# Optimization experiments

Measured on AMD Instinct MI355X. Metric: run time of the kernel, lower is better.

The kernel has to match this reference:

```python
"""Hybrid bidirectional encoder trunk: DEPTH interleaved layers (even layers use multi-head latent attention, odd layers use windowed GQA with ALiBi and sink logits). Every layer also cross-attends into 256 memory tokens and applies a SiLU gate path before one output projection.

Inputs:
  x_prompt (BATCH, SEQ, D_MODEL), x_sample (DEC_BATCH, DEC_SEQ, D_MODEL)
  mem_prompt (BATCH, 256, D_MODEL), mem_sample (DEC_BATCH, 256, D_MODEL)
  weights shared by both request groups.
Outputs: (y_prompt (BATCH, SEQ, D_MODEL), y_sample (DEC_BATCH, DEC_SEQ, D_MODEL)).
"""
import jax, jax.numpy as jnp
from jax import lax

D_MODEL = 1024
BATCH = 8
SEQ = 4096
DEPTH = 2
DEC_BATCH = 4
DEC_SEQ = 4096

N_MEM = 256
MEM_HEADS = 4
MEM_HEAD_DIM = 128
MEM_WIDTH = MEM_HEADS * MEM_HEAD_DIM

MLA_HEADS = 8
MLA_Q_RANK = 384
MLA_KV_RANK = 256
MLA_NOPE = 128
MLA_ROPE = 64
MLA_V = 128
MLA_QK = MLA_NOPE + MLA_ROPE
ROPE_THETA = 10000.0

SWA_HEADS = 16
SWA_KV_HEADS = 2
SWA_HEAD_DIM = 64
SWA_GROUP = SWA_HEADS // SWA_KV_HEADS
WINDOW = 128
BLOCK = 128

MIX_WIDTH = 1024
BRANCH_WIDTH = MIX_WIDTH + MEM_WIDTH
EPS = 1e-6
NEG = -1e30

N_A = (DEPTH + 1) // 2
N_B = DEPTH // 2

IN_A = MLA_Q_RANK + MLA_KV_RANK + MLA_ROPE + MEM_WIDTH + BRANCH_WIDTH
SPLIT_A = (MLA_Q_RANK, MLA_Q_RANK + MLA_KV_RANK, MLA_Q_RANK + MLA_KV_RANK + MLA_ROPE,
           MLA_Q_RANK + MLA_KV_RANK + MLA_ROPE + MEM_WIDTH)
SWA_Q_W = SWA_HEADS * SWA_HEAD_DIM
SWA_KV_W = SWA_KV_HEADS * SWA_HEAD_DIM
IN_B = SWA_Q_W + 2 * SWA_KV_W + MEM_WIDTH + BRANCH_WIDTH
SPLIT_B = (SWA_Q_W, SWA_Q_W + SWA_KV_W, SWA_Q_W + 2 * SWA_KV_W, SWA_Q_W + 2 * SWA_KV_W + MEM_WIDTH)


def rmsnorm(x, g):
    x32 = x.astype(jnp.float32)
    y = x32 * lax.rsqrt(jnp.mean(x32 * x32, axis=-1, keepdims=True) + EPS)
    return (y * g.astype(jnp.float32)).astype(x.dtype)


def rope_tables(seq):
    inv = 1.0 / (ROPE_THETA ** (jnp.arange(0, MLA_ROPE, 2, dtype=jnp.float32) / MLA_ROPE))
    ang = jnp.arange(seq, dtype=jnp.float32)[:, None] * inv[None, :]
    return jnp.cos(ang), jnp.sin(ang)


def apply_rope(x, cos, sin):
    half = x.shape[-1] // 2
    x1, x2 = x[..., :half], x[..., half:]
    c = cos.astype(x.dtype)
    s = sin.astype(x.dtype)
    return jnp.concatenate([x1 * c - x2 * s, x2 * c + x1 * s], axis=-1)


def alibi_slopes(n):
    return 2.0 ** (-8.0 * jnp.arange(1, n + 1, dtype=jnp.float32) / n)


def mla_mixer(c_q, c_kv, k_r, q_a_norm, w_q_b, kv_a_norm, w_kv_b, q_norm, k_norm):
    B, S, _ = c_q.shape
    q = (rmsnorm(c_q, q_a_norm) @ w_q_b).reshape(B, S, MLA_HEADS, MLA_QK)
    kv = (rmsnorm(c_kv, kv_a_norm) @ w_kv_b).reshape(B, S, MLA_HEADS, MLA_NOPE + MLA_V)
    k_nope, v = kv[..., :MLA_NOPE], kv[..., MLA_NOPE:]
    k = jnp.concatenate([k_nope, jnp.broadcast_to(k_r[:, :, None, :], (B, S, MLA_HEADS, MLA_ROPE))], axis=-1)
    q = rmsnorm(q, q_norm)
    k = rmsnorm(k, k_norm)
    cos, sin = rope_tables(S)
    cos, sin = cos[None, :, None, :], sin[None, :, None, :]
    q = jnp.concatenate([q[..., :MLA_NOPE], apply_rope(q[..., MLA_NOPE:], cos, sin)], axis=-1)
    k = jnp.concatenate([k[..., :MLA_NOPE], apply_rope(k[..., MLA_NOPE:], cos, sin)], axis=-1)
    nq = S // BLOCK
    qb = q.reshape(B, nq, BLOCK, MLA_HEADS, MLA_QK).transpose(1, 0, 2, 3, 4)
    scale = MLA_QK ** -0.5

    def attend(q_blk):
        s = jnp.einsum('bqhd,bkhd->bhqk', q_blk, k).astype(jnp.float32) * scale
        p = jax.nn.softmax(s, axis=-1).astype(v.dtype)
        return jnp.einsum('bhqk,bkhd->bqhd', p, v)

    o = lax.map(attend, qb)
    return o.transpose(1, 0, 2, 3, 4).reshape(B, S, MLA_HEADS * MLA_V)


def swa_mixer(q, k, v, q_norm, k_norm, sink):
    B, S, _ = q.shape
    q = rmsnorm(q.reshape(B, S, SWA_HEADS, SWA_HEAD_DIM), q_norm)
    k = rmsnorm(k.reshape(B, S, SWA_KV_HEADS, SWA_HEAD_DIM), k_norm)
    v = v.reshape(B, S, SWA_KV_HEADS, SWA_HEAD_DIM)
    nq = S // BLOCK
    pad = ((0, 0), (BLOCK, BLOCK), (0, 0), (0, 0))
    kp = jnp.pad(k, pad)
    vp = jnp.pad(v, pad)
    qb = q.reshape(B, nq, BLOCK, SWA_KV_HEADS, SWA_GROUP, SWA_HEAD_DIM).transpose(1, 0, 2, 3, 4, 5)
    slopes = alibi_slopes(SWA_HEADS).reshape(SWA_KV_HEADS, SWA_GROUP)[None, :, :, None, None]
    sink_l = sink.astype(jnp.float32).reshape(SWA_KV_HEADS, SWA_GROUP)[None, :, :, None, None]
    rel = jnp.arange(3 * BLOCK)[None, :] - BLOCK - jnp.arange(BLOCK)[:, None]
    dist = jnp.abs(rel).astype(jnp.float32)
    in_window = jnp.abs(rel) <= WINDOW
    scale = SWA_HEAD_DIM ** -0.5

    def attend(args):
        i, q_blk = args
        start = i * BLOCK
        k_blk = lax.dynamic_slice_in_dim(kp, start, 3 * BLOCK, axis=1)
        v_blk = lax.dynamic_slice_in_dim(vp, start, 3 * BLOCK, axis=1)
        key_pos = start - BLOCK + jnp.arange(3 * BLOCK)
        valid = in_window & ((key_pos >= 0) & (key_pos < S))[None, :]
        s = jnp.einsum('bqkgd,bjkd->bkgqj', q_blk, k_blk).astype(jnp.float32) * scale
        s = jnp.where(valid, s - slopes * dist, NEG)
        sk = jnp.broadcast_to(sink_l, s.shape[:-1] + (1,))
        p = jax.nn.softmax(jnp.concatenate([s, sk], axis=-1), axis=-1)[..., :-1]
        return jnp.einsum('bkgqj,bjkd->bqkgd', p.astype(v_blk.dtype), v_blk)

    o = lax.map(attend, (jnp.arange(nq), qb))
    return o.transpose(1, 0, 2, 3, 4, 5).reshape(B, S, SWA_Q_W)


def memory_attention(q, mem, mem_norm, w_mem_kv, q_norm, k_norm):
    B, S, _ = q.shape
    q = rmsnorm(q.reshape(B, S, MEM_HEADS, MEM_HEAD_DIM), q_norm)
    kv = rmsnorm(mem, mem_norm) @ w_mem_kv
    k = rmsnorm(kv[..., :MEM_WIDTH].reshape(B, N_MEM, MEM_HEADS, MEM_HEAD_DIM), k_norm)
    v = kv[..., MEM_WIDTH:].reshape(B, N_MEM, MEM_HEADS, MEM_HEAD_DIM)
    s = jnp.einsum('bshd,bnhd->bhsn', q, k).astype(jnp.float32) * (MEM_HEAD_DIM ** -0.5)
    p = jax.nn.softmax(s, axis=-1).astype(v.dtype)
    return jnp.einsum('bhsn,bnhd->bshd', p, v).reshape(B, S, MEM_WIDTH)


def trunk(x, mem, p):
    for i in range(DEPTH):
        h = rmsnorm(x, p['norm_in'][i])
        j = i // 2
        if i % 2 == 0:
            z = h @ p['a_w_in'][j]
            c_q, c_kv, k_r, q_mem, gate = jnp.split(z, SPLIT_A, axis=-1)
            mix = mla_mixer(c_q, c_kv, k_r, p['a_q_a_norm'][j], p['a_w_q_b'][j],
                            p['a_kv_a_norm'][j], p['a_w_kv_b'][j], p['a_q_norm'][j], p['a_k_norm'][j])
        else:
            z = h @ p['b_w_in'][j]
            q, k, v, q_mem, gate = jnp.split(z, SPLIT_B, axis=-1)
            mix = swa_mixer(q, k, v, p['b_q_norm'][j], p['b_k_norm'][j], p['b_sink'][j])
        mem_o = memory_attention(q_mem, mem, p['mem_norm'][i], p['w_mem_kv'][i],
                                 p['mem_q_norm'][i], p['mem_k_norm'][i])
        branch = jnp.concatenate([mix, mem_o], axis=-1) * jax.nn.silu(gate)
        x = x + branch @ p['w_out'][i]
    return x


def setup_inputs(seed: int = 0) -> dict:
    key = jax.random.key(seed)
    ks = jax.random.split(key, 24)
    f32 = jnp.float32

    def nrm(k, shape, scale):
        return jax.random.normal(k, shape, f32) * scale

    def gain(k, shape):
        return 1.0 + 0.02 * jax.random.normal(k, shape, f32)

    return {
        'x_prompt': nrm(ks[0], (BATCH, SEQ, D_MODEL), 1.0),
        'x_sample': nrm(ks[1], (DEC_BATCH, DEC_SEQ, D_MODEL), 1.0),
        'mem_prompt': nrm(ks[2], (BATCH, N_MEM, D_MODEL), 1.0),
        'mem_sample': nrm(ks[3], (DEC_BATCH, N_MEM, D_MODEL), 1.0),
        'norm_in': gain(ks[4], (DEPTH, D_MODEL)),
        'w_out': nrm(ks[5], (DEPTH, BRANCH_WIDTH, D_MODEL), BRANCH_WIDTH ** -0.5),
        'mem_norm': gain(ks[6], (DEPTH, D_MODEL)),
        'w_mem_kv': nrm(ks[7], (DEPTH, D_MODEL, 2 * MEM_WIDTH), D_MODEL ** -0.5),
        'mem_q_norm': gain(ks[8], (DEPTH, MEM_HEAD_DIM)),
        'mem_k_norm': gain(ks[9], (DEPTH, MEM_HEAD_DIM)),
        'a_w_in': nrm(ks[10], (N_A, D_MODEL, IN_A), D_MODEL ** -0.5),
        'a_q_a_norm': gain(ks[11], (N_A, MLA_Q_RANK)),
        'a_w_q_b': nrm(ks[12], (N_A, MLA_Q_RANK, MLA_HEADS * MLA_QK), MLA_Q_RANK ** -0.5),
        'a_kv_a_norm': gain(ks[13], (N_A, MLA_KV_RANK)),
        'a_w_kv_b': nrm(ks[14], (N_A, MLA_KV_RANK, MLA_HEADS * (MLA_NOPE + MLA_V)), MLA_KV_RANK ** -0.5),
        'a_q_norm': gain(ks[15], (N_A, MLA_QK)),
        'a_k_norm': gain(ks[16], (N_A, MLA_QK)),
        'b_w_in': nrm(ks[17], (N_B, D_MODEL, IN_B), D_MODEL ** -0.5),
        'b_q_norm': gain(ks[18], (N_B, SWA_HEAD_DIM)),
        'b_k_norm': gain(ks[19], (N_B, SWA_HEAD_DIM)),
        'b_sink': nrm(ks[20], (N_B, SWA_HEADS), 0.5),
    }


def reference(x_prompt, x_sample, mem_prompt, mem_sample, norm_in, w_out, mem_norm, w_mem_kv,
              mem_q_norm, mem_k_norm, a_w_in, a_q_a_norm, a_w_q_b, a_kv_a_norm, a_w_kv_b,
              a_q_norm, a_k_norm, b_w_in, b_q_norm, b_k_norm, b_sink):
    p = {
        'norm_in': norm_in, 'w_out': w_out, 'mem_norm': mem_norm, 'w_mem_kv': w_mem_kv,
        'mem_q_norm': mem_q_norm, 'mem_k_norm': mem_k_norm,
        'a_w_in': a_w_in, 'a_q_a_norm': a_q_a_norm, 'a_w_q_b': a_w_q_b, 'a_kv_a_norm': a_kv_a_norm,
        'a_w_kv_b': a_w_kv_b, 'a_q_norm': a_q_norm, 'a_k_norm': a_k_norm,
        'b_w_in': b_w_in, 'b_q_norm': b_q_norm, 'b_k_norm': b_k_norm, 'b_sink': b_sink,
    }
    y_prompt = trunk(x_prompt, mem_prompt, p)
    y_sample = trunk(x_sample, mem_sample, p)
    return (y_prompt, y_sample)
```

## Files before the change

kernel.hip:

```cpp
#include <hip/hip_runtime.h>
#include <hip/hip_bf16.h>
#include <hip/hip_cooperative_groups.h>
#include <cstdio>
#include <cstdint>
namespace cg = cooperative_groups;

#ifndef MK_COOP
#define MK_COOP 1
#endif

using bf16   = __hip_bfloat16;
using bf16x8 = __attribute__((ext_vector_type(8))) short;
using s16x4  = __attribute__((ext_vector_type(4))) short;
using f32x16 = __attribute__((ext_vector_type(16))) float;
using f32x4  = __attribute__((ext_vector_type(4))) float;
using u32x4  = __attribute__((ext_vector_type(4))) unsigned;
using u32x2  = __attribute__((ext_vector_type(2))) unsigned;
using bf2_t  = __attribute__((ext_vector_type(2))) __bf16;
#define DEVI __device__ __forceinline__
typedef const __attribute__((address_space(4))) float* cfloat_p;
#define SBAR() __builtin_amdgcn_sched_barrier(0)
#define LAUNDER_TID(tid) int tid = threadIdx.x; asm volatile("" : "+v"(tid))
#define LAUNDER_PTR(ptr) asm volatile("" : "+s"(ptr))

constexpr int NTOK = 49152, SEQ = 4096, NPROMPT_TOK = 32768;
constexpr int NMEMROW = 3072, NPROMPT_MEM = 2048;
constexpr float EPS = 1e-6f;
constexpr float LOG2E = 1.4426950408889634f;

constexpr size_t MiB = 1ull << 20;
constexpr size_t WA_BYTES = 2816ull * 1024 * 2, WB_BYTES = 3328ull * 1024 * 2, WO_BYTES = 1024ull * 1536 * 2, WM_BYTES = 1024ull * 1024 * 2;
constexpr size_t WQ_BYTES = 1536ull * 384 * 2, WKV_BYTES = 2048ull * 256 * 2, MEMKV_BYTES = 3072ull * 1024 * 2;
constexpr size_t OFF_WA = 0;
constexpr size_t OFF_WB = OFF_WA + WA_BYTES;
constexpr size_t OFF_WO = OFF_WB + WB_BYTES;
constexpr size_t OFF_WM = OFF_WO + 2 * WO_BYTES;
constexpr size_t OFF_WQ = OFF_WM + 2 * WM_BYTES;
constexpr size_t OFF_WKV = OFF_WQ + WQ_BYTES;
constexpr size_t OFF_MEMKV = OFF_WKV + WKV_BYTES;
constexpr size_t OFF_MEMB = OFF_MEMKV + 2 * MEMKV_BYTES;
constexpr size_t OFF_SS0 = OFF_MEMB + 3072ull * 1024 * 2;
constexpr size_t OFF_SS1 = OFF_SS0 + NTOK * 4ull;
constexpr size_t OFF_SSM = OFF_SS1 + NTOK * 4ull;
constexpr size_t OFF_ROPE = OFF_SSM + NMEMROW * 4ull;
constexpr size_t OFF_W_END = OFF_ROPE + 2ull * 4096 * 32 * 4;
constexpr size_t OFF_BAR = 60 * MiB - 16384;
static_assert(OFF_W_END <= OFF_BAR, "weight region overflow");
constexpr size_t OFF_XB = 60 * MiB, OFF_Q0 = 60 * MiB, OFF_K0 = 204 * MiB, OFF_V0 = 348 * MiB, OFF_ZA = 446 * MiB, OFF_MEMO0 = 446 * MiB;
constexpr size_t OFF_X1B = 204 * MiB, OFF_Z1A = 60 * MiB, OFF_KN = 180 * MiB, OFF_MEMO1 = 204 * MiB, OFF_Z1B = 300 * MiB;
constexpr size_t WS_NEED = 512 * MiB;

struct Params {
  const float *x_prompt, *x_sample, *mem_prompt, *mem_sample, *norm_in, *w_out, *mem_norm, *w_mem_kv, *mem_q_norm, *mem_k_norm;
  const float *a_w_in, *a_q_a_norm, *a_w_q_b, *a_kv_a_norm, *a_w_kv_b, *a_q_norm, *a_k_norm, *b_w_in, *b_q_norm, *b_k_norm, *b_sink;
  float* out; char* ws;
};

extern __shared__ __attribute__((aligned(16))) char g_smem[];
constexpr int LDS_BYTES = 131072;

DEVI int crow(int r, int hi) { return (r & 3) + 8 * (r >> 2) + 4 * hi; }
DEVI unsigned cvtpk(float lo, float hi) { unsigned r; asm volatile("v_cvt_pk_bf16_f32 %0, %1, %2" : "=v"(r) : "v"(lo), "v"(hi)); return r; }
DEVI float bflo(unsigned w) { return __uint_as_float(w << 16); }
DEVI float bfhi(unsigned w) { return __uint_as_float(w & 0xffff0000u); }
DEVI float swap_sum(float v) { auto rr = __builtin_amdgcn_permlane32_swap(__float_as_uint(v), __float_as_uint(v), false, false); return __uint_as_float(rr[0]) + __uint_as_float(rr[1]); }
DEVI float swap_max(float v) { auto rr = __builtin_amdgcn_permlane32_swap(__float_as_uint(v), __float_as_uint(v), false, false); return fmaxf(__uint_as_float(rr[0]), __uint_as_float(rr[1])); }
#define PK4(P, BASE, OUT) do { unsigned a0_ = cvtpk(P[BASE + 0], P[BASE + 1]), a1_ = cvtpk(P[BASE + 2], P[BASE + 3]);   \
    unsigned b0_ = cvtpk(P[BASE + 4], P[BASE + 5]), b1_ = cvtpk(P[BASE + 6], P[BASE + 7]);                              \
    auto r0_ = __builtin_amdgcn_permlane32_swap(a0_, b0_, false, false); auto r1_ = __builtin_amdgcn_permlane32_swap(a1_, b1_, false, false); \
    u32x4 w_ = {r0_[0], r1_[0], r0_[1], r1_[1]}; OUT = __builtin_bit_cast(bf16x8, w_); } while (0)
DEVI const float* x_row(const Params& p, int tok) { return tok < NPROMPT_TOK ? p.x_prompt + (size_t)tok * 1024 : p.x_sample + (size_t)(tok - NPROMPT_TOK) * 1024; }
DEVI const float* mem_row(const Params& p, int r) { return r < NPROMPT_MEM ? p.mem_prompt + (size_t)r * 1024 : p.mem_sample + (size_t)(r - NPROMPT_MEM) * 1024; }
DEVI int remap_tile(int it) {
  const int G = gridDim.x, b = blockIdx.x;
  return (G & 7) ? it * G + b : it * G + (b & 7) * (G >> 3) + (b >> 3);
}

DEVI void wt_job(const float* __restrict__ W, const float* __restrict__ g, bf16* __restrict__ out, int K, int N, int Npad, long gt, long gsz) {
  const int nq = Npad >> 2; const long total = (long)nq * (K >> 3);
  for (long i = gt; i < total; i += gsz) {
    const int n4 = (int)(i % nq) << 2; const int k0 = (int)(i / nq) << 3;
    f32x4 v[8];
    if (n4 < N) {
#pragma unroll
      for (int j = 0; j < 8; ++j) { v[j] = *reinterpret_cast<const f32x4*>(W + (size_t)(k0 + j) * N + n4); const float gj = g ? g[k0 + j] : 1.f; v[j][0] *= gj; v[j][1] *= gj; v[j][2] *= gj; v[j][3] *= gj; }
    } else {
#pragma unroll
      for (int j = 0; j < 8; ++j) v[j] = f32x4{0.f, 0.f, 0.f, 0.f};
    }
#pragma unroll
    for (int c = 0; c < 4; ++c)
      *reinterpret_cast<u32x4*>(out + (size_t)(n4 + c) * K + k0) = u32x4{cvtpk(v[0][c], v[1][c]), cvtpk(v[2][c], v[3][c]), cvtpk(v[4][c], v[5][c]), cvtpk(v[6][c], v[7][c])};
  }
}
DEVI void row_job4(const Params& p, int r0, int lane) {
  char* ws = p.ws;
  f32x4 v[4][4];
#pragma unroll
  for (int k = 0; k < 4; ++k) { const int r = r0 + k;
    const float* src = r < NTOK ? x_row(p, r) : mem_row(p, r - NTOK);
#pragma unroll
    for (int i = 0; i < 2; ++i) { v[k][2 * i] = *reinterpret_cast<const f32x4*>(src + lane * 8 + 512 * i); v[k][2 * i + 1] = *reinterpret_cast<const f32x4*>(src + lane * 8 + 512 * i + 4); } }
#pragma unroll
  for (int k = 0; k < 4; ++k) { const int r = r0 + k;
    bf16* dst = r < NTOK ? (bf16*)(ws + OFF_XB) + (size_t)r * 1024 : (bf16*)(ws + OFF_MEMB) + (size_t)(r - NTOK) * 1024;
    float ss = 0.f;
#pragma unroll
    for (int i = 0; i < 2; ++i) { const f32x4 a = v[k][2 * i], c = v[k][2 * i + 1];
      ss += a[0] * a[0] + a[1] * a[1] + a[2] * a[2] + a[3] * a[3] + c[0] * c[0] + c[1] * c[1] + c[2] * c[2] + c[3] * c[3];
      *reinterpret_cast<u32x4*>(dst + lane * 8 + 512 * i) = u32x4{cvtpk(a[0], a[1]), cvtpk(a[2], a[3]), cvtpk(c[0], c[1]), cvtpk(c[2], c[3])}; }
#pragma unroll
    for (int o = 32; o > 0; o >>= 1) ss += __shfl_xor(ss, o, 64);
    if (lane == 0) { if (r < NTOK) ((float*)(ws + OFF_SS0))[r] = ss; else ((float*)(ws + OFF_SSM))[r - NTOK] = ss; }
  }
}
DEVI void phase_prep(const Params& p) {
  char* ws = p.ws; LAUNDER_TID(tid);
  const long gt = (long)blockIdx.x * 512 + tid, gsz = (long)gridDim.x * 512;
  wt_job(p.a_w_in, p.norm_in, (bf16*)(ws + OFF_WA), 1024, 2752, 2816, gt, gsz);
  wt_job(p.b_w_in, p.norm_in + 1024, (bf16*)(ws + OFF_WB), 1024, 3328, 3328, gt, gsz);
  wt_job(p.w_out, nullptr, (bf16*)(ws + OFF_WO), 1536, 1024, 1024, gt, gsz);
  wt_job(p.w_out + 1536 * 1024, nullptr, (bf16*)(ws + OFF_WO + WO_BYTES), 1536, 1024, 1024, gt, gsz);
  wt_job(p.w_mem_kv, p.mem_norm, (bf16*)(ws + OFF_WM), 1024, 1024, 1024, gt, gsz);
  wt_job(p.w_mem_kv + 1024 * 1024, p.mem_norm + 1024, (bf16*)(ws + OFF_WM + WM_BYTES), 1024, 1024, 1024, gt, gsz);
  wt_job(p.a_w_q_b, p.a_q_a_norm, (bf16*)(ws + OFF_WQ), 384, 1536, 1536, gt, gsz);
  wt_job(p.a_w_kv_b, p.a_kv_a_norm, (bf16*)(ws + OFF_WKV), 256, 2048, 2048, gt, gsz);
  float* rc = (float*)(ws + OFF_ROPE); float* rs = rc + 4096 * 32;
  for (long i = gt; i < 4096 * 32; i += gsz) {
    const int pos = (int)(i >> 5), f = (int)(i & 31);
    const float inv = exp2f(-(float)f * (13.287712379549449f / 32.f));
    float rev = (float)pos * inv * 0.15915494309189535f; rev -= floorf(rev);
    rc[i] = __builtin_amdgcn_cosf(rev); rs[i] = __builtin_amdgcn_sinf(rev);
  }
  float* ss1 = (float*)(ws + OFF_SS1);
  for (long i = gt; i < NTOK; i += gsz) ss1[i] = 0.f;
  const int wid = tid >> 6, lane = tid & 63;
  const int nw = gridDim.x * 8;
  for (int r = (blockIdx.x * 8 + wid) * 4; r < NTOK + NMEMROW; r += nw * 4) row_job4(p, r, lane);
}

enum { G_Z0 = 0, G_MKV0 = 1, G_MKV1 = 2, G_OUT0 = 3, G_Z1 = 4, G_OUT1 = 5 };
constexpr int BK = 64, HALF = 128, HT = HALF * BK;
DEVI int lds_byte(int r, int c) { int st = (r >> 4) * 2 + (c >> 5), rr = r & 15, cc = c & 31, ob = rr * 64 + cc * 2; return st * 1024 + (ob ^ (((ob >> 9) & 1) << 5)); }
DEVI void stage_rc(int b, int& R, int& C) { int st = b / 1024, sb = b % 1024, swz = sb ^ (((sb >> 9) & 1) << 5); R = (st >> 1) * 16 + swz / 64; C = (st & 1) * 32 + (swz % 64) / 2; }

template <int MODE> DEVI const bf16* a_ptr(const Params& p, int kt, int& lda) {
  char* ws = p.ws; const int k = kt * 64;
  if constexpr (MODE == G_Z0) { lda = 1024; return (const bf16*)(ws + OFF_XB) + k; }
  else if constexpr (MODE == G_MKV0 || MODE == G_MKV1) { lda = 1024; return (const bf16*)(ws + OFF_MEMB) + k; }
  else if constexpr (MODE == G_Z1) { lda = 1024; return (const bf16*)(ws + OFF_X1B) + k; }
  else if constexpr (MODE == G_OUT0) {
    if (k < 1024) { lda = 1536; return (const bf16*)(ws + OFF_Q0) + (k >> 7) * 192 + (k & 127); }
    lda = 512; return (const bf16*)(ws + OFF_MEMO0) + (k - 1024);
  } else {
    if (k < 1024) { lda = 1280; return (const bf16*)(ws + OFF_Z1A) + k; }
    lda = 512; return (const bf16*)(ws + OFF_MEMO1) + (k - 1024);
  }
}

template <int MODE>
DEVI void gemm_tile(const Params& p, int pm, int pn) {
  constexpr int K = (MODE == G_OUT0 || MODE == G_OUT1) ? 1536 : 1024;
  constexpr int nt = K / BK;
  char* ws = p.ws; LAUNDER_TID(tid);
  const bf16* Bt = (const bf16*)(ws + (MODE == G_Z0 ? OFF_WA : MODE == G_MKV0 ? OFF_WM : MODE == G_MKV1 ? OFF_WM + WM_BYTES : MODE == G_OUT0 ? OFF_WO : MODE == G_Z1 ? OFF_WB : OFF_WO + WO_BYTES));
  bf16* shm = (bf16*)g_smem;
  const int brow = pm * 256, bcol = pn * 256;
#define SA(b, h) (shm + ((b) * 2 + (h)) * HT)
#define SB(b, h) (shm + (4 + (b) * 2 + (h)) * HT)
#define STAGE_B(P, half, kt) do { const bf16* _g = Bt + (size_t)(bcol + (half) * HALF) * K + (size_t)(kt) * BK;              \
    _Pragma("unroll") for (int _i = 0; _i < 2; ++_i)                                                                          \
      __builtin_amdgcn_global_load_lds((const unsigned*)(_g + ((st_rc[_i] & 255) * K + (st_rc[_i] >> 8))), (unsigned*)((char*)(P) + tid * 16 + _i * 8192), 16, 0, 0); } while (0)
#define STAGE_A(P, half, kt) do { int _lda; const bf16* _g = a_ptr<MODE>(p, (kt), _lda) + (size_t)(brow + (half) * HALF) * _lda; \
    _Pragma("unroll") for (int _i = 0; _i < 2; ++_i)                                                                          \
      __builtin_amdgcn_global_load_lds((const unsigned*)(_g + ((st_rc[_i] & 255) * _lda + (st_rc[_i] >> 8))), (unsigned*)((char*)(P) + tid * 16 + _i * 8192), 16, 0, 0); } while (0)
#define LDA(dst, b, h) for (int m = 0; m < 4; ++m) for (int k = 0; k < 2; ++k) \
    dst[m][k] = *reinterpret_cast<const bf16x8*>((char*)SA(b, h) + lds_byte(wr * 64 + m * 16 + fr, k * 32 + fq * 8))
#define LDB(dst, b, h) for (int n = 0; n < 2; ++n) for (int k = 0; k < 2; ++k) \
    dst[n][k] = *reinterpret_cast<const bf16x8*>((char*)SB(b, h) + lds_byte(wc * 32 + n * 16 + fr, k * 32 + fq * 8))
#define MMA(ai, bj, At_, Bt_) do { __builtin_amdgcn_s_setprio(1); \
    for (int m = 0; m < 4; ++m) for (int n = 0; n < 2; ++n) for (int k = 0; k < 2; ++k) \
      acc[ai][bj][m][n] = __builtin_amdgcn_mfma_f32_16x16x32_bf16(Bt_[n][k], At_[m][k], acc[ai][bj][m][n], 0, 0, 0); \
    __builtin_amdgcn_s_setprio(0); } while (0)
#define WAIT_V(n) asm volatile("s_waitcnt vmcnt(" #n ")" ::: "memory")
#define WAIT_L(n) asm volatile("s_waitcnt lgkmcnt(" #n ")" ::: "memory")
#define BAR __builtin_amdgcn_s_barrier()
  const int wid = tid >> 6, lane = tid & 63, wr = wid >> 2, wc = wid & 3, fr = lane & 15, fq = lane >> 4;
  f32x4 acc[2][2][4][2] = {};
  bf16x8 At[4][2], B0[2][2], B1[2][2];
  int st_rc[2];
#pragma unroll
  for (int i = 0; i < 2; ++i) { int r_, c_; stage_rc(tid * 16 + i * 8192, r_, c_); st_rc[i] = r_ | (c_ << 8); }
  __syncthreads();
  STAGE_B(SB(0, 0), 0, 0); STAGE_A(SA(0, 0), 0, 0);
  STAGE_B(SB(0, 1), 1, 0); STAGE_A(SA(0, 1), 1, 0);
  if (wr == 1) BAR;
  WAIT_V(4); BAR;
  STAGE_B(SB(1, 0), 0, 1); STAGE_A(SA(1, 0), 0, 1); STAGE_B(SB(1, 1), 1, 1);
  WAIT_V(6); BAR;
  for (int t = 0; t < nt - 2; t += 2) {
    LDB(B0, 0, 0); SBAR(); LDA(At, 0, 0); STAGE_A(SA(1, 1), 1, t + 1);
    WAIT_L(8); BAR; WAIT_L(0); MMA(0, 0, At, B0); BAR; SBAR();
    LDB(B1, 0, 1); STAGE_B(SB(0, 0), 0, t + 2);
    BAR; WAIT_L(0); MMA(0, 1, At, B1); BAR;
    LDA(At, 0, 1); STAGE_A(SA(0, 0), 0, t + 2);
    BAR; WAIT_L(0); MMA(1, 0, At, B0); BAR; SBAR();
    STAGE_B(SB(0, 1), 1, t + 2);
    WAIT_V(6); BAR; MMA(1, 1, At, B1); BAR;
    LDB(B0, 1, 0); SBAR(); LDA(At, 1, 0); STAGE_A(SA(0, 1), 1, t + 2);
    WAIT_L(8); BAR; WAIT_L(0); MMA(0, 0, At, B0); BAR; SBAR();
    LDB(B1, 1, 1); STAGE_B(SB(1, 0), 0, t + 3);
    BAR; WAIT_L(0); MMA(0, 1, At, B1); BAR;
    LDA(At, 1, 1); STAGE_A(SA(1, 0), 0, t + 3);
    BAR; WAIT_L(0); MMA(1, 0, At, B0); BAR; SBAR();
    STAGE_B(SB(1, 1), 1, t + 3);
    WAIT_V(6); BAR; MMA(1, 1, At, B1); BAR;
  }
  { LDB(B0, 0, 0); LDA(At, 0, 0); STAGE_A(SA(1, 1), 1, nt - 1);
    BAR; WAIT_L(0); MMA(0, 0, At, B0); BAR;
    LDB(B1, 0, 1); BAR; WAIT_L(0); MMA(0, 1, At, B1); BAR;
    LDA(At, 0, 1); WAIT_V(4); BAR; WAIT_L(0); MMA(1, 0, At, B0); MMA(1, 1, At, B1); BAR; }
  { LDB(B0, 1, 0); LDA(At, 1, 0); WAIT_V(2); BAR; WAIT_L(0); MMA(0, 0, At, B0); BAR;
    LDB(B1, 1, 1); WAIT_V(0); BAR; WAIT_L(0); MMA(0, 1, At, B1); BAR;
    LDA(At, 1, 1); BAR; WAIT_L(0); MMA(1, 0, At, B0); MMA(1, 1, At, B1); BAR; }
  if (wr == 0) BAR;
#undef SA
#undef SB
#undef STAGE_A
#undef STAGE_B
#undef LDA
#undef LDB
#undef MMA
  float rs8[2][4];
  if constexpr (MODE == G_Z0 || MODE == G_Z1 || MODE == G_MKV0 || MODE == G_MKV1) {
    const float* ssp = (const float*)(ws + (MODE == G_Z0 ? OFF_SS0 : MODE == G_Z1 ? OFF_SS1 : OFF_SSM));
#pragma unroll
    for (int ai = 0; ai < 2; ++ai)
#pragma unroll
      for (int m = 0; m < 4; ++m) rs8[ai][m] = ssp[brow + ai * HALF + wr * 64 + m * 16 + fr];
#pragma unroll
    for (int ai = 0; ai < 2; ++ai)
#pragma unroll
      for (int m = 0; m < 4; ++m) rs8[ai][m] = rsqrtf(rs8[ai][m] * (1.f / 1024.f) + EPS);
  }
#pragma unroll
  for (int ai = 0; ai < 2; ++ai) {
    f32x4 resv[4][4];
    if constexpr (MODE == G_OUT0 || MODE == G_OUT1) {
#pragma unroll
      for (int m = 0; m < 4; ++m) { const int row = brow + ai * HALF + wr * 64 + m * 16 + fr;
        const float* res = (MODE == G_OUT0) ? x_row(p, row) : p.out + (size_t)row * 1024;
#pragma unroll
        for (int bj = 0; bj < 2; ++bj)
#pragma unroll
          for (int n = 0; n < 2; ++n) resv[m][bj * 2 + n] = *reinterpret_cast<const f32x4*>(res + bcol + bj * HALF + wc * 32 + n * 16 + fq * 4); }
    }
#pragma unroll
    for (int m = 0; m < 4; ++m) {
      const int row = brow + ai * HALF + wr * 64 + m * 16 + fr;
      if constexpr (MODE == G_Z0 || MODE == G_Z1 || MODE == G_MKV0 || MODE == G_MKV1) {
        const float rs = rs8[ai][m];
#pragma unroll
        for (int bj = 0; bj < 2; ++bj) {
          const f32x4 a0 = acc[ai][bj][m][0], a1 = acc[ai][bj][m][1];
          const unsigned x0 = cvtpk(a0[0] * rs, a0[1] * rs), x1 = cvtpk(a0[2] * rs, a0[3] * rs);
          const unsigned y0 = cvtpk(a1[0] * rs, a1[1] * rs), y1 = cvtpk(a1[2] * rs, a1[3] * rs);
          const auto s0 = __builtin_amdgcn_permlane16_swap(x0, y0, false, false), s1 = __builtin_amdgcn_permlane16_swap(x1, y1, false, false);
          const u32x4 w = {s0[0], s1[0], s0[1], s1[1]};
          const int col = bcol + bj * HALF + wc * 32 + (fq & 1) * 16 + (fq >> 1) * 8;
          if constexpr (MODE == G_Z0) {
            if (col < 704) *reinterpret_cast<u32x4*>((bf16*)(ws + OFF_ZA) + (size_t)row * 704 + col) = w;
            else if (col < 2752) *reinterpret_cast<u32x4*>((bf16*)p.out + (size_t)row * 2048 + (col - 704)) = w;
          } else if constexpr (MODE == G_Z1) {
            if (col < 1280) *reinterpret_cast<u32x4*>((bf16*)(ws + OFF_Z1A) + (size_t)row * 1280 + col) = w;
            else *reinterpret_cast<u32x4*>((bf16*)(ws + OFF_Z1B) + (size_t)row * 2048 + (col - 1280)) = w;
          } else {
            *reinterpret_cast<u32x4*>((bf16*)(ws + OFF_MEMKV + (MODE == G_MKV1 ? MEMKV_BYTES : 0)) + (size_t)row * 1024 + col) = w;
          }
        }
      } else {
        float* dst = p.out + (size_t)row * 1024;
        float ssl = 0.f;
#pragma unroll
        for (int bj = 0; bj < 2; ++bj)
#pragma unroll
          for (int n = 0; n < 2; ++n) {
            const int col = bcol + bj * HALF + wc * 32 + n * 16 + fq * 4;
            const f32x4 a = acc[ai][bj][m][n];
            f32x4 x = resv[m][bj * 2 + n];
            x[0] += a[0]; x[1] += a[1]; x[2] += a[2]; x[3] += a[3];
            *reinterpret_cast<f32x4*>(dst + col) = x;
            if constexpr (MODE == G_OUT0) {
              ssl += x[0] * x[0] + x[1] * x[1] + x[2] * x[2] + x[3] * x[3];
              *reinterpret_cast<u32x2*>((bf16*)(ws + OFF_X1B) + (size_t)row * 1024 + col) = u32x2{cvtpk(x[0], x[1]), cvtpk(x[2], x[3])};
            }
          }
        if constexpr (MODE == G_OUT0) {
          ssl += __shfl_xor(ssl, 16, 64); ssl += __shfl_xor(ssl, 32, 64);
          if (fq == 0) atomicAdd((float*)(ws + OFF_SS1) + row, ssl);
        }
      }
    }
  }
}

template <int MODE> DEVI void gemm_tiles_grouped(const Params& p, int t, int nM, int nN) {
  constexpr int WGM = 8;
  const int nig = WGM * nN, gid = t / nig, fm = gid * WGM, gsz = min(nM - fm, WGM);
  const int pm = fm + ((t % nig) % gsz), pn = (t % nig) / gsz;
  gemm_tile<MODE>(p, pm, pn);
}

DEVI void phase_gemm1(const Params& p) {
  constexpr int NZ = 192 * 11, NT = NZ + 2 * 48;
  for (int it = 0;; ++it) {
    const int t = remap_tile(it); if (it * (int)gridDim.x >= NT) break; if (t >= NT) continue;
    if (t < NZ) gemm_tiles_grouped<G_Z0>(p, t, 192, 11);
    else { const int u = t - NZ; if (u < 48) gemm_tile<G_MKV0>(p, u % 12, u / 12); else gemm_tile<G_MKV1>(p, (u - 48) % 12, (u - 48) / 12); }
  }
}
template <int MODE> DEVI void phase_gemm_simple(const Params& p, int nN) {
  const int NT = 192 * nN;
  for (int it = 0;; ++it) {
    const int t = remap_tile(it); if (it * (int)gridDim.x >= NT) break; if (t >= NT) continue;
    gemm_tiles_grouped<MODE>(p, t, 192, nN);
  }
}

DEVI int swz128(int row, int ch) { return row * 128 + ((ch ^ ((row >> 1) & 7)) << 4); }

template <int KDIM, int NB>
DEVI void small_gemm(const bf16* __restrict__ A  , int lda, const bf16* __restrict__ W  ,
                     f32x16 (&acc)[NB], float& ssrow, int tid) {
  constexpr int NC = KDIM / 64, WPT = NB * 32 * 8 / 512;
  const int wid = tid >> 6, lane = tid & 63, r32 = lane & 31, hi = lane >> 5;
  char* lds = g_smem;
  int aoff[4], woff[WPT];
#pragma unroll
  for (int i_ = 0; i_ < 4; ++i_) { const int q_ = tid + 512 * i_, row_ = q_ >> 3, ch_ = (q_ & 7) ^ ((row_ >> 1) & 7); aoff[i_] = row_ * lda + ch_ * 8; }
#pragma unroll
  for (int i_ = 0; i_ < WPT; ++i_) { const int q_ = tid + 512 * i_, row_ = q_ >> 3, ch_ = (q_ & 7) ^ ((row_ >> 1) & 7); woff[i_] = row_ * KDIM + ch_ * 8; }
#define SG_LOAD(b, c) do { const bf16* ag_ = A + (c) * 64; const bf16* wg_ = W + (c) * 64;                                     \
    _Pragma("unroll") for (int i_ = 0; i_ < 4; ++i_)                                                                           \
      __builtin_amdgcn_global_load_lds((const unsigned*)(ag_ + aoff[i_]), (unsigned*)(lds + (b) * 32768 + (tid + 512 * i_) * 16), 16, 0, 0); \
    _Pragma("unroll") for (int i_ = 0; i_ < WPT; ++i_)                                                                         \
      __builtin_amdgcn_global_load_lds((const unsigned*)(wg_ + woff[i_]), (unsigned*)(lds + 65536 + (b) * 32768 + (tid + 512 * i_) * 16), 16, 0, 0); } while (0)
#pragma unroll
  for (int nb = 0; nb < NB; ++nb) acc[nb] = f32x16{};
  float ss = 0.f;
  __syncthreads();
  SG_LOAD(0, 0); asm volatile("s_waitcnt vmcnt(0)" ::: "memory"); __syncthreads();
#pragma unroll 1
  for (int c = 0; c < NC; ++c) {
    const int b = c & 1;
    if (c + 1 < NC) SG_LOAD(b ^ 1, c + 1);
#pragma unroll
    for (int ks = 0; ks < 4; ++ks) {
      const int ch = ks * 2 + hi;
      const bf16x8 a = *reinterpret_cast<const bf16x8*>(lds + b * 32768 + swz128(wid * 32 + r32, ch));
      const u32x4 au = __builtin_bit_cast(u32x4, a);
#pragma unroll
      for (int j = 0; j < 4; ++j) { const float lo = bflo(au[j]), h2 = bfhi(au[j]); ss += lo * lo + h2 * h2; }
#pragma unroll
      for (int nb = 0; nb < NB; ++nb) {
        const bf16x8 w = *reinterpret_cast<const bf16x8*>(lds + 65536 + b * 32768 + swz128(nb * 32 + r32, ch));
        acc[nb] = __builtin_amdgcn_mfma_f32_32x32x16_bf16(w, a, acc[nb], 0, 0, 0);
      }
      SBAR();
    }
    asm volatile("s_waitcnt vmcnt(0)" ::: "memory"); __syncthreads();
  }
  ssrow = swap_sum(ss);
#undef SG_LOAD
}

DEVI void rope_pair(f32x16& x1, f32x16& x2, const float* __restrict__ rc, const float* __restrict__ rs, int pos, int hi) {
#pragma unroll
  for (int g = 0; g < 4; ++g) {
    const f32x4 c = *reinterpret_cast<const f32x4*>(rc + pos * 32 + 8 * g + 4 * hi);
    const f32x4 s = *reinterpret_cast<const f32x4*>(rs + pos * 32 + 8 * g + 4 * hi);
#pragma unroll
    for (int j = 0; j < 4; ++j) { const float a = x1[4 * g + j], b = x2[4 * g + j]; x1[4 * g + j] = a * c[j] - b * s[j]; x2[4 * g + j] = b * c[j] + a * s[j]; }
  }
}
DEVI void store_blk(bf16* __restrict__ dst  , const f32x16& v, int hi) {
  bf16x8 o0, o1; PK4(v, 0, o0); PK4(v, 8, o1);
  *reinterpret_cast<bf16x8*>(dst + hi * 8) = o0; *reinterpret_cast<bf16x8*>(dst + 16 + hi * 8) = o1;
}

DEVI void scale_gain_blk(f32x16& v, const f32x16& a, float f, const float* __restrict__ gain  , int hi) {
#pragma unroll
  for (int g = 0; g < 4; ++g) {
    const f32x4 gn = *reinterpret_cast<const f32x4*>(gain + 8 * g + 4 * hi);
#pragma unroll
    for (int j = 0; j < 4; ++j) v[4 * g + j] = a[4 * g + j] * (f * gn[j]);
  }
}
DEVI void gain_inplace(f32x16& v, float f, const float* __restrict__ gain, int hi) {
  float gs[32];
  cfloat_p cg = (cfloat_p)(uintptr_t)gain;
#pragma unroll
  for (int i = 0; i < 32; ++i) gs[i] = cg[i];
#pragma unroll
  for (int g = 0; g < 4; ++g)
#pragma unroll
    for (int j = 0; j < 4; ++j) v[4 * g + j] *= f * (hi ? gs[8 * g + 4 + j] : gs[8 * g + j]);
}
DEVI void rope_cs(int pos, int i, float& c, float& s) {
  const float inv = __builtin_amdgcn_exp2f(-(float)i * (13.287712379549449f / 32.f)) * 0.15915494309189535f;
  float rev = (float)pos * inv; rev -= floorf(rev);
  c = __builtin_amdgcn_cosf(rev); s = __builtin_amdgcn_sinf(rev);
}
DEVI void rope_inplace(f32x16& x1, f32x16& x2, int pos, int hi) {
#pragma unroll
  for (int g = 0; g < 4; ++g)
#pragma unroll
    for (int j = 0; j < 4; ++j) { float c, s; rope_cs(pos, 8 * g + 4 * hi + j, c, s);
      const float a = x1[4 * g + j], b = x2[4 * g + j]; x1[4 * g + j] = a * c - b * s; x2[4 * g + j] = b * c + a * s; }
}
DEVI void p2_epi_q(const Params& p, f32x16 (&acc)[6], float rs, int tok, int h, int hi) {
  char* ws = p.ws; LAUNDER_PTR(ws);
  float hs = 0.f;
#pragma unroll
  for (int nb = 0; nb < 6; ++nb)
#pragma unroll
    for (int r = 0; r < 16; ++r) hs += acc[nb][r] * acc[nb][r];
  hs = swap_sum(hs) * rs * rs;
  const float f = rs * rsqrtf(hs * (1.f / 192.f) + EPS) * (0.07216878364870322f * LOG2E);
  const int pos = tok & (SEQ - 1);
  bf16* dst = (bf16*)(ws + OFF_Q0) + (size_t)tok * 1536 + h * 192;
  SBAR();
  gain_inplace(acc[4], f, p.a_q_norm + 128, hi); gain_inplace(acc[5], f, p.a_q_norm + 160, hi);
  rope_inplace(acc[4], acc[5], pos, hi);
  store_blk(dst + 128, acc[4], hi); SBAR(); store_blk(dst + 160, acc[5], hi); SBAR();
#pragma unroll
  for (int nb = 0; nb < 4; ++nb) { gain_inplace(acc[nb], f, p.a_q_norm + nb * 32, hi); store_blk(dst + nb * 32, acc[nb], hi); SBAR(); }
}
DEVI void p2_epi_k(const Params& p, f32x16 (&acc)[4], float rs, int tok, int h, int hi, const u32x2 (&kra)[4], const u32x2 (&krb)[4], float kq) {
  char* ws = p.ws; LAUNDER_PTR(ws);
  const int pos = tok & (SEQ - 1);
  float ks = 0.f;
#pragma unroll
  for (int nb = 0; nb < 4; ++nb)
#pragma unroll
    for (int r = 0; r < 16; ++r) ks += acc[nb][r] * acc[nb][r];
  ks = swap_sum(ks * rs * rs + kq);
  const float rk = rsqrtf(ks * (1.f / 192.f) + EPS);
  bf16* kd = (bf16*)(ws + OFF_K0) + (size_t)tok * 1536 + h * 192;
  SBAR();
  float g1s[32], g2s[32];
  { cfloat_p ck = (cfloat_p)(uintptr_t)p.a_k_norm;
#pragma unroll
    for (int i = 0; i < 32; ++i) { g1s[i] = ck[128 + i]; g2s[i] = ck[160 + i]; } }
#pragma unroll
  for (int hf = 0; hf < 2; ++hf) {
    float x1[8], x2[8];
#pragma unroll
    for (int gg = 0; gg < 2; ++gg) {
      const int g = 2 * hf + gg;
      const u32x2 a = kra[g], b = krb[g];
      const float av[4] = {bflo(a[0]), bfhi(a[0]), bflo(a[1]), bfhi(a[1])}, bv[4] = {bflo(b[0]), bfhi(b[0]), bflo(b[1]), bfhi(b[1])};
#pragma unroll
      for (int j = 0; j < 4; ++j) { float c, sn; rope_cs(pos, 8 * g + 4 * hi + j, c, sn);
        const float u = av[j] * rk * (hi ? g1s[8 * g + 4 + j] : g1s[8 * g + j]), w = bv[j] * rk * (hi ? g2s[8 * g + 4 + j] : g2s[8 * g + j]);
        x1[4 * gg + j] = u * c - w * sn; x2[4 * gg + j] = w * c + u * sn; }
    }
    bf16x8 o1, o2; PK4(x1, 0, o1); PK4(x2, 0, o2);
    *reinterpret_cast<bf16x8*>(kd + 128 + hf * 16 + hi * 8) = o1; *reinterpret_cast<bf16x8*>(kd + 160 + hf * 16 + hi * 8) = o2;
  }
#pragma unroll
  for (int nb = 0; nb < 4; ++nb) { gain_inplace(acc[nb], rs * rk, p.a_k_norm + nb * 32, hi); store_blk(kd + nb * 32, acc[nb], hi); SBAR(); }
}
DEVI void p2_epi_v(const Params& p, f32x16 (&acc)[4], float rs, int tok, int h, int hi) {
  char* ws = p.ws; LAUNDER_PTR(ws);
  bf16* vd = (bf16*)(ws + OFF_V0) + (size_t)tok * 1024 + h * 128;
#pragma unroll
  for (int nb = 0; nb < 4; ++nb) {
#pragma unroll
// ... 539 lines not shown
```

Baseline: 2.755 ms.

## Prefetch next GEMM tile's first K-slice during current tile's tail

The persistent GEMM loop now computes the next tile's coordinates and issues the global-to-LDS loads for its first K step while the current tile finishes its last MMAs. The next tile then skips its initial staging and wait. This hides the pipeline fill latency between consecutive tiles. The epilogue also loads residuals in pairs of rows with explicit vmcnt waits so the outstanding prefetch loads are accounted for. The cost is extra control flow and tighter vmcnt bookkeeping, and there is a risk of LDS hazards if the barriers do not cover the buffer reuse.

```diff
diff --git a/kernel.hip b/kernel.hip
--- a/kernel.hip
+++ b/kernel.hip
@@ -159,19 +159,25 @@
 }
 
 template <int MODE>
-DEVI void gemm_tile(const Params& p, int pm, int pn) {
+DEVI void gemm_tile(const Params& p, int pm, int pn, bool pre = false, bool has_next = false, int pm2 = 0, int pn2 = 0) {
   constexpr int K = (MODE == G_OUT0 || MODE == G_OUT1) ? 1536 : 1024;
   constexpr int nt = K / BK;
   char* ws = p.ws; LAUNDER_TID(tid);
   const bf16* Bt = (const bf16*)(ws + (MODE == G_Z0 ? OFF_WA : MODE == G_MKV0 ? OFF_WM : MODE == G_MKV1 ? OFF_WM + WM_BYTES : MODE == G_OUT0 ? OFF_WO : MODE == G_Z1 ? OFF_WB : OFF_WO + WO_BYTES));
   bf16* shm = (bf16*)g_smem;
-  const int brow = pm * 256, bcol = pn * 256;
+  const int brow = pm * 256, bcol = pn * 256, brow2 = pm2 * 256, bcol2 = pn2 * 256;
 #define SA(b, h) (shm + ((b) * 2 + (h)) * HT)
 #define SB(b, h) (shm + (4 + (b) * 2 + (h)) * HT)
 #define STAGE_B(P, half, kt) do { const bf16* _g = Bt + (size_t)(bcol + (half) * HALF) * K + (size_t)(kt) * BK;              \
     _Pragma("unroll") for (int _i = 0; _i < 2; ++_i)                                                                          \
       __builtin_amdgcn_global_load_lds((const unsigned*)(_g + ((st_rc[_i] & 255) * K + (st_rc[_i] >> 8))), (unsigned*)((char*)(P) + tid * 16 + _i * 8192), 16, 0, 0); } while (0)
 #define STAGE_A(P, half, kt) do { int _lda; const bf16* _g = a_ptr<MODE>(p, (kt), _lda) + (size_t)(brow + (half) * HALF) * _lda; \
+    _Pragma("unroll") for (int _i = 0; _i < 2; ++_i)                                                                          \
+      __builtin_amdgcn_global_load_lds((const unsigned*)(_g + ((st_rc[_i] & 255) * _lda + (st_rc[_i] >> 8))), (unsigned*)((char*)(P) + tid * 16 + _i * 8192), 16, 0, 0); } while (0)
+#define STAGE_B2(P, half) do { const bf16* _g = Bt + (size_t)(bcol2 + (half) * HALF) * K;                                       \
+    _Pragma("unroll") for (int _i = 0; _i < 2; ++_i)                                                                          \
+      __builtin_amdgcn_global_load_lds((const unsigned*)(_g + ((st_rc[_i] & 255) * K + (st_rc[_i] >> 8))), (unsigned*)((char*)(P) + tid * 16 + _i * 8192), 16, 0, 0); } while (0)
+#define STAGE_A2(P, half) do { int _lda; const bf16* _g = a_ptr<MODE>(p, 0, _lda) + (size_t)(brow2 + (half) * HALF) * _lda;       \
     _Pragma("unroll") for (int _i = 0; _i < 2; ++_i)                                                                          \
       __builtin_amdgcn_global_load_lds((const unsigned*)(_g + ((st_rc[_i] & 255) * _lda + (st_rc[_i] >> 8))), (unsigned*)((char*)(P) + tid * 16 + _i * 8192), 16, 0, 0); } while (0)
 #define LDA(dst, b, h) for (int m = 0; m < 4; ++m) for (int k = 0; k < 2; ++k) \
@@ -191,13 +197,16 @@
   int st_rc[2];
 #pragma unroll
   for (int i = 0; i < 2; ++i) { int r_, c_; stage_rc(tid * 16 + i * 8192, r_, c_); st_rc[i] = r_ | (c_ << 8); }
-  __syncthreads();
-  STAGE_B(SB(0, 0), 0, 0); STAGE_A(SA(0, 0), 0, 0);
-  STAGE_B(SB(0, 1), 1, 0); STAGE_A(SA(0, 1), 1, 0);
+  if (pre) { BAR; }
+  else { __syncthreads();
+    STAGE_B(SB(0, 0), 0, 0); STAGE_A(SA(0, 0), 0, 0);
+    STAGE_B(SB(0, 1), 1, 0); STAGE_A(SA(0, 1), 1, 0); }
   if (wr == 1) BAR;
-  WAIT_V(4); BAR;
+  if (!pre) WAIT_V(4);
+  BAR;
   STAGE_B(SB(1, 0), 0, 1); STAGE_A(SA(1, 0), 0, 1); STAGE_B(SB(1, 1), 1, 1);
-  WAIT_V(6); BAR;
+  if (!pre) WAIT_V(6);
+  BAR;
   for (int t = 0; t < nt - 2; t += 2) {
     LDB(B0, 0, 0); SBAR(); LDA(At, 0, 0); STAGE_A(SA(1, 1), 1, t + 1);
     WAIT_L(8); BAR; WAIT_L(0); MMA(0, 0, At, B0); BAR; SBAR();
@@ -220,24 +229,31 @@
     BAR; WAIT_L(0); MMA(0, 0, At, B0); BAR;
     LDB(B1, 0, 1); BAR; WAIT_L(0); MMA(0, 1, At, B1); BAR;
     LDA(At, 0, 1); WAIT_V(4); BAR; WAIT_L(0); MMA(1, 0, At, B0); MMA(1, 1, At, B1); BAR; }
-  { LDB(B0, 1, 0); LDA(At, 1, 0); WAIT_V(2); BAR; WAIT_L(0); MMA(0, 0, At, B0); BAR;
-    LDB(B1, 1, 1); WAIT_V(0); BAR; WAIT_L(0); MMA(0, 1, At, B1); BAR;
+  if (has_next) {
+    STAGE_B2(SB(0, 0), 0); STAGE_A2(SA(0, 0), 0); STAGE_B2(SB(0, 1), 1); STAGE_A2(SA(0, 1), 1); }
+  { LDB(B0, 1, 0); LDA(At, 1, 0); if (has_next) WAIT_V(10); else WAIT_V(2); BAR; WAIT_L(0); MMA(0, 0, At, B0); BAR;
+    LDB(B1, 1, 1); if (has_next) WAIT_V(8); else WAIT_V(0); BAR; WAIT_L(0); MMA(0, 1, At, B1); BAR;
     LDA(At, 1, 1); BAR; WAIT_L(0); MMA(1, 0, At, B0); MMA(1, 1, At, B1); BAR; }
   if (wr == 0) BAR;
 #undef SA
 #undef SB
 #undef STAGE_A
 #undef STAGE_B
+#undef STAGE_A2
+#undef STAGE_B2
 #undef LDA
 #undef LDB
 #undef MMA
+  int brow_e = brow, bcol_e = bcol; asm volatile("" : "+s"(brow_e), "+s"(bcol_e));
+  LAUNDER_TID(te); const int wr_e = te >> 8, wc_e = (te >> 6) & 3, fr_e = te & 15, fq_e = (te & 63) >> 4;
   float rs8[2][4];
   if constexpr (MODE == G_Z0 || MODE == G_Z1 || MODE == G_MKV0 || MODE == G_MKV1) {
     const float* ssp = (const float*)(ws + (MODE == G_Z0 ? OFF_SS0 : MODE == G_Z1 ? OFF_SS1 : OFF_SSM));
 #pragma unroll
     for (int ai = 0; ai < 2; ++ai)
 #pragma unroll
-      for (int m = 0; m < 4; ++m) rs8[ai][m] = ssp[brow + ai * HALF + wr * 64 + m * 16 + fr];
+      for (int m = 0; m < 4; ++m) rs8[ai][m] = ssp[brow_e + ai * HALF + wr_e * 64 + m * 16 + fr_e];
+    asm volatile("s_waitcnt vmcnt(0)" ::: "memory");
 #pragma unroll
     for (int ai = 0; ai < 2; ++ai)
 #pragma unroll
@@ -246,18 +262,21 @@
 #pragma unroll
   for (int ai = 0; ai < 2; ++ai) {
     f32x4 resv[4][4];
-    if constexpr (MODE == G_OUT0 || MODE == G_OUT1) {
-#pragma unroll
-      for (int m = 0; m < 4; ++m) { const int row = brow + ai * HALF + wr * 64 + m * 16 + fr;
-        const float* res = (MODE == G_OUT0) ? x_row(p, row) : p.out + (size_t)row * 1024;
-#pragma unroll
-        for (int bj = 0; bj < 2; ++bj)
-#pragma unroll
-          for (int n = 0; n < 2; ++n) resv[m][bj * 2 + n] = *reinterpret_cast<const f32x4*>(res + bcol + bj * HALF + wc * 32 + n * 16 + fq * 4); }
-    }
 #pragma unroll
     for (int m = 0; m < 4; ++m) {
-      const int row = brow + ai * HALF + wr * 64 + m * 16 + fr;
+      const int row = brow_e + ai * HALF + wr_e * 64 + m * 16 + fr_e;
+      if constexpr (MODE == G_OUT0 || MODE == G_OUT1) {
+        if ((m & 1) == 0) {
+#pragma unroll
+          for (int mm = m; mm < m + 2; ++mm) { const int row2 = brow_e + ai * HALF + wr_e * 64 + mm * 16 + fr_e;
+            const float* res = (MODE == G_OUT0) ? x_row(p, row2) : p.out + (size_t)row2 * 1024;
+#pragma unroll
+            for (int bj = 0; bj < 2; ++bj)
+#pragma unroll
+              for (int n = 0; n < 2; ++n) resv[mm][bj * 2 + n] = *reinterpret_cast<const f32x4*>(res + bcol_e + bj * HALF + wc_e * 32 + n * 16 + fq_e * 4); }
+          asm volatile("s_waitcnt vmcnt(0)" ::: "memory");
+        }
+      }
       if constexpr (MODE == G_Z0 || MODE == G_Z1 || MODE == G_MKV0 || MODE == G_MKV1) {
         const float rs = rs8[ai][m];
 #pragma unroll
@@ -267,7 +286,7 @@
           const unsigned y0 = cvtpk(a1[0] * rs, a1[1] * rs), y1 = cvtpk(a1[2] * rs, a1[3] * rs);
           const auto s0 = __builtin_amdgcn_permlane16_swap(x0, y0, false, false), s1 = __builtin_amdgcn_permlane16_swap(x1, y1, false, false);
           const u32x4 w = {s0[0], s1[0], s0[1], s1[1]};
-          const int col = bcol + bj * HALF + wc * 32 + (fq & 1) * 16 + (fq >> 1) * 8;
+          const int col = bcol_e + bj * HALF + wc_e * 32 + (fq_e & 1) * 16 + (fq_e >> 1) * 8;
           if constexpr (MODE == G_Z0) {
             if (col < 704) *reinterpret_cast<u32x4*>((bf16*)(ws + OFF_ZA) + (size_t)row * 704 + col) = w;
             else if (col < 2752) *reinterpret_cast<u32x4*>((bf16*)p.out + (size_t)row * 2048 + (col - 704)) = w;
@@ -285,7 +304,7 @@
         for (int bj = 0; bj < 2; ++bj)
 #pragma unroll
           for (int n = 0; n < 2; ++n) {
-            const int col = bcol + bj * HALF + wc * 32 + n * 16 + fq * 4;
+            const int col = bcol_e + bj * HALF + wc_e * 32 + n * 16 + fq_e * 4;
             const f32x4 a = acc[ai][bj][m][n];
             f32x4 x = resv[m][bj * 2 + n];
             x[0] += a[0]; x[1] += a[1]; x[2] += a[2]; x[3] += a[3];
@@ -297,33 +316,38 @@
           }
         if constexpr (MODE == G_OUT0) {
           ssl += __shfl_xor(ssl, 16, 64); ssl += __shfl_xor(ssl, 32, 64);
-          if (fq == 0) atomicAdd((float*)(ws + OFF_SS1) + row, ssl);
+          if (fq_e == 0) atomicAdd((float*)(ws + OFF_SS1) + row, ssl);
         }
       }
     }
   }
 }
 
-template <int MODE> DEVI void gemm_tiles_grouped(const Params& p, int t, int nM, int nN) {
+DEVI void tile_coords(int t, int nM, int nN, int& pm, int& pn) {
   constexpr int WGM = 8;
   const int nig = WGM * nN, gid = t / nig, fm = gid * WGM, gsz = min(nM - fm, WGM);
-  const int pm = fm + ((t % nig) % gsz), pn = (t % nig) / gsz;
-  gemm_tile<MODE>(p, pm, pn);
-}
-
+  pm = fm + ((t % nig) % gsz); pn = (t % nig) / gsz;
+}
 DEVI void phase_gemm1(const Params& p) {
   constexpr int NZ = 192 * 11, NT = NZ + 2 * 48;
+  bool pre = false;
   for (int it = 0;; ++it) {
     const int t = remap_tile(it); if (it * (int)gridDim.x >= NT) break; if (t >= NT) continue;
-    if (t < NZ) gemm_tiles_grouped<G_Z0>(p, t, 192, 11);
-    else { const int u = t - NZ; if (u < 48) gemm_tile<G_MKV0>(p, u % 12, u / 12); else gemm_tile<G_MKV1>(p, (u - 48) % 12, (u - 48) / 12); }
+    if (t < NZ) {
+      const int t2 = remap_tile(it + 1); const bool hn = ((it + 1) * (int)gridDim.x < NT) && (t2 < NZ);
+      int pm, pn, pm2 = 0, pn2 = 0; tile_coords(t, 192, 11, pm, pn); if (hn) tile_coords(t2, 192, 11, pm2, pn2);
+      gemm_tile<G_Z0>(p, pm, pn, pre, hn, pm2, pn2); pre = hn;
+    } else { const int u = t - NZ; pre = false; if (u < 48) gemm_tile<G_MKV0>(p, u % 12, u / 12); else gemm_tile<G_MKV1>(p, (u - 48) % 12, (u - 48) / 12); }
   }
 }
 template <int MODE> DEVI void phase_gemm_simple(const Params& p, int nN) {
   const int NT = 192 * nN;
+  bool pre = false;
   for (int it = 0;; ++it) {
-    const int t = remap_tile(it); if (it * (int)gridDim.x >= NT) break; if (t >= NT) continue;
-    gemm_tiles_grouped<MODE>(p, t, 192, nN);
+    const int t = remap_tile(it); if (it * (int)gridDim.x >= NT) break; if (t >= NT) { pre = false; continue; }
+    const int t2 = remap_tile(it + 1); const bool hn = ((it + 1) * (int)gridDim.x < NT) && (t2 < NT);
+    int pm, pn, pm2 = 0, pn2 = 0; tile_coords(t, 192, nN, pm, pn); if (hn) tile_coords(t2, 192, nN, pm2, pn2);
+    gemm_tile<MODE>(p, pm, pn, pre, hn, pm2, pn2); pre = hn;
   }
 }
 
```

New measurement: 2.724 ms. No clear change (-1.1%).
